# Kernel tuning notes

Measured on AMD Instinct MI355X. Metric: run time of the kernel, lower is better.

Reference implementation:

```python
import jax, jax.numpy as jnp
from jax import lax

D_MODEL = 1024
BATCH = 4
SEQ = 8192
DEPTH = 2
DEC_BATCH = 32
DEC_SEQ = 1
PAST_LEN = 16384

N_A_LAYERS = DEPTH // 2
N_B_LAYERS = DEPTH - N_A_LAYERS
POOL_WINDOWS = (2, 4, 8, 16)
N_POOL_GROUPS = len(POOL_WINDOWS)
POOL_GROUP_DIM = D_MODEL // N_POOL_GROUPS
POOL_BUF = max(POOL_WINDOWS) - 1
D_FF = ((8 * D_MODEL // 3 + 255) // 256) * 256
HEAD_DIM = 128
N_HEADS = D_MODEL // HEAD_DIM
DILATED_GROUPS = ((128, 1), (512, 4), (2048, 16))
N_DIL = len(DILATED_GROUPS)
WINDOW_MAX = max(w for w, _ in DILATED_GROUPS)
ATTN_BLOCK = 128
ROT_DIM = HEAD_DIM // 4
ROPE_THETA = 500000.0
RMS_EPS = 1e-6


def rms_norm(x, g):
    xf = x.astype(jnp.float32)
    y = xf * lax.rsqrt(jnp.mean(xf * xf, axis=-1, keepdims=True) + RMS_EPS)
    return (y * g.astype(jnp.float32)).astype(x.dtype)


def swiglu(x, w_in, w_out):
    gu = x @ w_in
    g, u = jnp.split(gu, 2, axis=-1)
    return (jax.nn.silu(g) * u) @ w_out


def partial_rope(x, pos):
    half = ROT_DIM // 2
    inv_freq = ROPE_THETA ** (-jnp.arange(0, ROT_DIM, 2, dtype=jnp.float32) / ROT_DIM)
    ang = pos.astype(jnp.float32)[:, None] * inv_freq[None, :]
    cos = jnp.cos(ang)[:, None, :]
    sin = jnp.sin(ang)[:, None, :]
    xr = x[..., :ROT_DIM].astype(jnp.float32)
    x1, x2 = xr[..., :half], xr[..., half:]
    rot = jnp.concatenate([x1 * cos - x2 * sin, x2 * cos + x1 * sin], axis=-1)
    return jnp.concatenate([rot.astype(x.dtype), x[..., ROT_DIM:]], axis=-1)


def pool_mixer(u_ext, pos0, w_group, scale, w_o):
    B, n_ext, D = u_ext.shape
    T = n_ext - POOL_BUF
    cs = jnp.cumsum(u_ext.astype(jnp.float32), axis=1)
    cs = jnp.pad(cs, ((0, 0), (1, 0), (0, 0)))
    hi = cs[:, POOL_BUF + 1:]
    cur = u_ext[:, POOL_BUF:].astype(jnp.float32)
    pos = pos0 + jnp.arange(T, dtype=jnp.int32)
    parts = []
    for g, w in enumerate(POOL_WINDOWS):
        c = slice(g * POOL_GROUP_DIM, (g + 1) * POOL_GROUP_DIM)
        lo = lax.slice_in_dim(cs, POOL_BUF + 1 - w, POOL_BUF + 1 - w + T, axis=1)[..., c]
        cnt = jnp.minimum(pos + 1, w).astype(jnp.float32)[None, :, None]
        parts.append((hi[..., c] - lo) / cnt - cur[..., c])
    p = jnp.stack(parts, axis=2).astype(u_ext.dtype)
    z = jnp.einsum('btgc,gcd->btgd', p, w_group).reshape(B, T, D) * scale
    return z @ w_o


def dilated_attn_prompt(q, k, v, window, dil):
    B, S, H, E = q.shape
    sw = window // dil
    L = S // dil
    nb = -(-L // ATTN_BLOCK)
    Lp = nb * ATTN_BLOCK

    def to_sub(a):
        a = a.reshape(B, L, dil, H, E).transpose(0, 2, 1, 3, 4)
        a = jnp.pad(a, ((0, 0), (0, 0), (0, Lp - L), (0, 0), (0, 0)))
        return a.reshape(B, dil, nb, ATTN_BLOCK, H, E)

    def with_prev(a):
        prev = jnp.pad(a, ((0, 0), (0, 0), (1, 0), (0, 0), (0, 0), (0, 0)))[:, :, :nb]
        return jnp.concatenate([prev, a], axis=3)

    qb = to_sub(q)
    kc = with_prev(to_sub(k))
    vc = with_prev(to_sub(v))
    s = jnp.einsum('brnqhe,brnkhe->brnhqk', qb, kc,
                   preferred_element_type=jnp.float32) * (HEAD_DIM ** -0.5)
    blk = jnp.arange(nb)[:, None, None]
    qi = blk * ATTN_BLOCK + jnp.arange(ATTN_BLOCK)[None, :, None]
    kj = (blk - 1) * ATTN_BLOCK + jnp.arange(2 * ATTN_BLOCK)[None, None, :]
    diff = qi - kj
    valid = (diff >= 0) & (diff <= sw) & (kj >= 0)
    s = jnp.where(valid[None, None, :, None], s, -jnp.inf)
    m = jnp.max(s, axis=-1, keepdims=True)
    p = jnp.exp(s - m)
    den = jnp.sum(p, axis=-1, keepdims=True)
    o = jnp.einsum('brnhqk,brnkhe->brnqhe', (p / den).astype(v.dtype), vc)
    lse = (m + jnp.log(den))[..., 0]
    o = o.reshape(B, dil, Lp, H, E)[:, :, :L].transpose(0, 2, 1, 3, 4).reshape(B, S, H, E)
    lse = lse.transpose(0, 1, 2, 4, 3).reshape(B, dil, Lp, H)[:, :, :L]
    lse = lse.transpose(0, 2, 1, 3).reshape(B, S, H)
    return o, lse


def dilated_attn_sample(q, k_ext, v_ext, window, dil):
    B, T, H, E = q.shape
    n_past = k_ext.shape[1] - T
    sw = window // dil
    idx = n_past + jnp.arange(T)[:, None] - dil * jnp.arange(sw + 1)[None, :]
    valid = idx >= 0
    idx = jnp.maximum(idx, 0)
    kg = k_ext[:, idx]
    vg = v_ext[:, idx]
    s = jnp.einsum('bthe,btkhe->bthk', q, kg,
                   preferred_element_type=jnp.float32) * (HEAD_DIM ** -0.5)
    s = jnp.where(valid[None, :, None, :], s, -jnp.inf)
    m = jnp.max(s, axis=-1, keepdims=True)
    p = jnp.exp(s - m)
    den = jnp.sum(p, axis=-1, keepdims=True)
    o = jnp.einsum('bthk,btkhe->bthe', (p / den).astype(v_ext.dtype), vg)
    lse = (m + jnp.log(den))[..., 0]
    return o, lse


def combine_by_denominator(outs, lses):
    a = jax.nn.softmax(jnp.stack(lses, axis=0), axis=0)
    o = jnp.stack(outs, axis=0).astype(jnp.float32)
    return jnp.sum(a[..., None] * o, axis=0)


def trunk(x, pos0, pool_prev, k_past, v_past, p):
    B, T, D = x.shape
    pos = pos0 + jnp.arange(T, dtype=jnp.int32)
    pool_new = []
    k_all = v_all = k_state = v_state = None
    for l in range(DEPTH):
        if l == N_A_LAYERS:
            kv = rms_norm(x, p['kv_norm']) @ p['w_kv']
            k, v = jnp.split(kv, 2, axis=-1)
            k = partial_rope(k.reshape(B, T, N_HEADS, HEAD_DIM), pos)
            v = v.reshape(B, T, N_HEADS, HEAD_DIM)
            if k_past is None:
                k_all, v_all = k, v
                n_keep = min(WINDOW_MAX, T)
            else:
                k_all = jnp.concatenate([k_past.astype(k.dtype), k], axis=1)
                v_all = jnp.concatenate([v_past.astype(v.dtype), v], axis=1)
                n_keep = k_past.shape[1]
            k_state = k_all[:, k_all.shape[1] - n_keep:]
            v_state = v_all[:, v_all.shape[1] - n_keep:]
        x = x + 0.5 * swiglu(rms_norm(x, p['ffn1_norm'][l]), p['ffn1_w_in'][l], p['ffn1_w_out'][l])
        h = rms_norm(x, p['mix_norm'][l])
        if l < N_A_LAYERS:
            prev = jnp.zeros((B, POOL_BUF, D), h.dtype) if pool_prev is None else pool_prev[l].astype(h.dtype)
            u_ext = jnp.concatenate([prev, h], axis=1)
            pool_new.append(u_ext[:, -POOL_BUF:])
            x = x + pool_mixer(u_ext, pos0, p['pool_w_group'][l], p['pool_scale'][l], p['pool_w_o'][l])
        else:
            b = l - N_A_LAYERS
            q = (h @ p['attn_w_q'][b]).reshape(B, T, N_DIL * N_HEADS, HEAD_DIM)
            q = partial_rope(q, pos).reshape(B, T, N_DIL, N_HEADS, HEAD_DIM)
            outs, lses = [], []
            for g, (w, d) in enumerate(DILATED_GROUPS):
                if k_past is None:
                    o, s = dilated_attn_prompt(q[:, :, g], k_all, v_all, w, d)
                else:
                    o, s = dilated_attn_sample(q[:, :, g], k_all, v_all, w, d)
                outs.append(o)
                lses.append(s)
            att = combine_by_denominator(outs, lses).reshape(B, T, N_HEADS * HEAD_DIM).astype(x.dtype)
            x = x + att @ p['attn_w_o'][b]
        x = x + 0.5 * swiglu(rms_norm(x, p['ffn2_norm'][l]), p['ffn2_w_in'][l], p['ffn2_w_out'][l])
    y = rms_norm(x, p['final_norm'])
    return y, jnp.stack(pool_new, axis=0), k_state, v_state


def setup_inputs(seed: int = 0) -> dict:
    key = jax.random.key(seed)
    ks = jax.random.split(key, 24)
    f32 = jnp.float32

    def nrm(k, shape, scale):
        return jax.random.normal(k, shape, f32) * scale

    def gain(k, shape):
        return 1.0 + 0.02 * jax.random.normal(k, shape, f32)

    wb = min(WINDOW_MAX, PAST_LEN)
    qw = N_DIL * N_HEADS * HEAD_DIM
    hw = N_HEADS * HEAD_DIM
    return {
        'x_prompt': nrm(ks[0], (BATCH, SEQ, D_MODEL), 1.0),
        'x_sample': nrm(ks[1], (DEC_BATCH, DEC_SEQ, D_MODEL), 1.0),
        'state_pool': nrm(ks[2], (N_A_LAYERS, DEC_BATCH, POOL_BUF, D_MODEL), 1.0),
        'cache_k': nrm(ks[3], (DEC_BATCH, wb, N_HEADS, HEAD_DIM), 1.0),
        'cache_v': nrm(ks[4], (DEC_BATCH, wb, N_HEADS, HEAD_DIM), 1.0),
        'ffn1_norm': gain(ks[5], (DEPTH, D_MODEL)),
        'ffn1_w_in': nrm(ks[6], (DEPTH, D_MODEL, 2 * D_FF), D_MODEL ** -0.5),
        'ffn1_w_out': nrm(ks[7], (DEPTH, D_FF, D_MODEL), D_FF ** -0.5),
        'mix_norm': gain(ks[8], (DEPTH, D_MODEL)),
        'ffn2_norm': gain(ks[9], (DEPTH, D_MODEL)),
        'ffn2_w_in': nrm(ks[10], (DEPTH, D_MODEL, 2 * D_FF), D_MODEL ** -0.5),
        'ffn2_w_out': nrm(ks[11], (DEPTH, D_FF, D_MODEL), D_FF ** -0.5),
        'pool_w_group': nrm(ks[12], (N_A_LAYERS, N_POOL_GROUPS, POOL_GROUP_DIM, POOL_GROUP_DIM), POOL_GROUP_DIM ** -0.5),
        'pool_scale': gain(ks[13], (N_A_LAYERS, D_MODEL)),
        'pool_w_o': nrm(ks[14], (N_A_LAYERS, D_MODEL, D_MODEL), D_MODEL ** -0.5),
        'kv_norm': gain(ks[15], (D_MODEL,)),
        'w_kv': nrm(ks[16], (D_MODEL, 2 * hw), D_MODEL ** -0.5),
        'attn_w_q': nrm(ks[17], (N_B_LAYERS, D_MODEL, qw), D_MODEL ** -0.5),
        'attn_w_o': nrm(ks[18], (N_B_LAYERS, hw, D_MODEL), hw ** -0.5),
        'final_norm': gain(ks[19], (D_MODEL,)),
    }


def reference(x_prompt, x_sample, state_pool, cache_k, cache_v,
              ffn1_norm, ffn1_w_in, ffn1_w_out, mix_norm, ffn2_norm, ffn2_w_in, ffn2_w_out,
              pool_w_group, pool_scale, pool_w_o, kv_norm, w_kv, attn_w_q, attn_w_o, final_norm):
    params = {
        'ffn1_norm': ffn1_norm, 'ffn1_w_in': ffn1_w_in, 'ffn1_w_out': ffn1_w_out,
        'mix_norm': mix_norm,
        'ffn2_norm': ffn2_norm, 'ffn2_w_in': ffn2_w_in, 'ffn2_w_out': ffn2_w_out,
        'pool_w_group': pool_w_group, 'pool_scale': pool_scale, 'pool_w_o': pool_w_o,
        'kv_norm': kv_norm, 'w_kv': w_kv, 'attn_w_q': attn_w_q, 'attn_w_o': attn_w_o,
        'final_norm': final_norm,
    }
    past_len = PAST_LEN
    y_prompt, pool_p, k_p, v_p = trunk(x_prompt, 0, None, None, None, params)
    y_sample, pool_s, k_s, v_s = trunk(x_sample, past_len, state_pool, cache_k, cache_v, params)
    return (y_prompt, y_sample, pool_p, pool_s, k_p, v_p, k_s, v_s)
```

## Files before the change

### kernel.hip

```cpp
#include <hip/hip_runtime.h>
#include <hip/hip_cooperative_groups.h>
#include <cstdio>
#include <cstdint>
namespace cg = cooperative_groups;

#define LAS __attribute__((address_space(3)))
#if defined(__HIP_DEVICE_COMPILE__)
#define GAS __attribute__((address_space(1)))
#else
#define GAS
#endif
typedef unsigned short bf16_t;
typedef short bf16x8 __attribute__((ext_vector_type(8)));
typedef short s16x4 __attribute__((ext_vector_type(4)));
typedef float f32x4 __attribute__((ext_vector_type(4)));
typedef float f32x2 __attribute__((ext_vector_type(2)));
typedef unsigned u32x4 __attribute__((ext_vector_type(4)));
typedef unsigned u32x2 __attribute__((ext_vector_type(2)));

constexpr int D = 1024, FF = 2816, NB = 4, SEQ = 8192, MP = NB * SEQ  , NS = 32  ;
constexpr int MT = MP + 256;
constexpr int MV = MP + NS;
constexpr int NH = 8, HD = 128, WMAX = 2048, PB = 15;
constexpr int NQ = 3 * D;
// ... 26 lines not shown
constexpr size_t WS_VB = WS_KB + (size_t)MT * D * 2;
constexpr size_t WS_QB = WS_VB + (size_t)MT * D * 2;
constexpr size_t WS_OG = WS_QB + (size_t)MT * NQ * 2;
constexpr size_t WS_END = WS_OG + (size_t)3 * MT * D * 2;

constexpr int LDS_BYTES = 147456;

struct Params {
    const float* in[20];
    float* out;
    unsigned char* ws;
    double invf[16];
};

__device__ __forceinline__ unsigned cvt_pk_bf16(float lo, float hi) { unsigned r; asm volatile("v_cvt_pk_bf16_f32 %0, %1, %2" : "=v"(r) : "v"(lo), "v"(hi)); return r; }
__device__ __forceinline__ float bf2f(unsigned short b) { return __uint_as_float((unsigned)b << 16); }
__device__ __forceinline__ float wave_sum(float v) {
#pragma unroll
    for (int o = 1; o < 64; o <<= 1) v += __shfl_xor(v, o);
    return v;
}
__device__ __forceinline__ float wave_max(float v) {
#pragma unroll
    for (int o = 1; o < 64; o <<= 1) v = fmaxf(v, __shfl_xor(v, o));
    return v;
}

namespace pg8 {
constexpr int BM = 256, BK = 64, HALF = 128, HTB = HALF * BK * 2, STAGE_BYTES = 8 * HTB, NXCD = 8, WGM = 8;
__host__ __device__ __forceinline__ int lds_byte(int r, int c) { const int st = (r >> 4) * 2 + (c >> 5), rr = r & 15, cc = c & 31, ob = rr * 64 + cc * 2; return st * 1024 + (ob ^ (((ob >> 9) & 1) << 5)); }
__host__ __device__ __forceinline__ void stage_rc(int b, int& R, int& C) { const int st = b / 1024, sb = b % 1024, swz = sb ^ (((sb >> 9) & 1) << 5); R = (st >> 1) * 16 + swz / 64; C = (st & 1) * 32 + (swz % 64) / 2; }
__host__ __device__ __forceinline__ int perm32(int rho) { const int n = rho >> 4, i = rho & 15; return 8 * (i >> 2) + 4 * n + (i & 3); }

struct Unit { int pm, pn; };
struct Gemm { const GAS bf16_t* A; const GAS bf16_t* Bt; int M, N, K, lda, acol; };

struct StaticOrder {
    int nM, nN, nwg, G, c;
    __device__ void init(int M, int N, int G_, int c_) { nM = M / BM; nN = N / BM; nwg = nM * nN; G = G_; c = c_; }
    __device__ bool next(int i, Unit& u) const {
        const long L = (long)i * G + c; if (L >= nwg) return false;
        int wgid = (int)L; { const int q = nwg / NXCD, r = nwg % NXCD, xcd = wgid % NXCD, off = wgid / NXCD; wgid = (xcd < r ? xcd * (q + 1) : r * (q + 1) + (xcd - r) * q) + off; }
        const int nig = WGM * nN, gid = wgid / nig, fm = gid * WGM, gsz = (nM - fm) < WGM ? (nM - fm) : WGM;
        u.pm = fm + ((wgid % nig) % gsz); u.pn = (wgid % nig) / gsz; return true;
    }
};

template <class Epi>
__device__ __forceinline__ void gemm_phase(LAS unsigned char* lds, const Gemm g, const StaticOrder& S, const Epi& E) {
    const bool PERMR = E.perm();
    const int tid = threadIdx.x, wid = __builtin_amdgcn_readfirstlane(tid >> 6), lane = tid & 63, wr = wid >> 2, wc = wid & 3, fr = lane & 15, fq = lane >> 4;
    const int K = g.K, nt = K / BK;
    unsigned voffA[2], voffB[2];
#pragma unroll
    for (int i = 0; i < 2; ++i) { int R, C; stage_rc(tid * 16 + i * 8192, R, C); const int Rb = PERMR ? ((R & ~31) + perm32(R & 31)) : R;
        voffA[i] = (unsigned)(R * g.lda + C) * 2u; voffB[i] = (unsigned)(Rb * K + C) * 2u; }
    const size_t kstep = (size_t)(BK * 2);
    const size_t hstepA = (size_t)HALF * g.lda * 2, hstepB = (size_t)HALF * K * 2;
    const unsigned ldsw = (unsigned)wid * 1024u;
    const int aoff = lds_byte(wr * 64 + fr, fq * 8), boff = lds_byte(wc * 32 + fr, fq * 8);
#define PG8_SA(b, h) (((b) * 2 + (h)) * HTB)
#define PG8_SB(b, h) ((4 + (b) * 2 + (h)) * HTB)
#define PG8_STAGE(bufoff, gbase, voff) do { _Pragma("unroll") for (int _i = 0; _i < 2; ++_i) \
        __builtin_amdgcn_global_load_lds((const unsigned*)((const char*)(gbase) + (voff)[_i]), (LAS unsigned*)(lds + (bufoff) + ldsw + _i * 8192), 16, 0, 0); } while (0)
#define PG8_LDA(dst, b, h) do { _Pragma("unroll") for (int m = 0; m < 4; ++m) _Pragma("unroll") for (int k = 0; k < 2; ++k) dst[m][k] = *(const LAS bf16x8*)(lds + PG8_SA(b, h) + aoff + m * 2048 + k * 1024); } while (0)
#define PG8_LDB(dst, b, h) do { _Pragma("unroll") for (int n = 0; n < 2; ++n) _Pragma("unroll") for (int k = 0; k < 2; ++k) dst[n][k] = *(const LAS bf16x8*)(lds + PG8_SB(b, h) + boff + n * 2048 + k * 1024); } while (0)
#define PG8_MMA(ai, bj, At, Bt) do { __builtin_amdgcn_s_setprio(1); _Pragma("unroll") for (int m = 0; m < 4; ++m) _Pragma("unroll") for (int n = 0; n < 2; ++n) _Pragma("unroll") for (int k = 0; k < 2; ++k) \
        acc[ai][bj][m][n] = __builtin_amdgcn_mfma_f32_16x16x32_bf16(Bt[n][k], At[m][k], acc[ai][bj][m][n], 0, 0, 0); __builtin_amdgcn_s_setprio(0); } while (0)
#define PG8_WAIT_V(n) asm volatile("s_waitcnt vmcnt(" #n ")" ::: "memory")
#define PG8_WAIT_L(n) asm volatile("s_waitcnt lgkmcnt(" #n ")" ::: "memory")
#define PG8_BAR __builtin_amdgcn_s_barrier()
#define PG8_SCHED __builtin_amdgcn_sched_barrier(0)
    Unit cur, nxt; int ui = 0;
    if (!S.next(0, cur)) return;
    f32x4 acc[2][2][4][2];
#pragma unroll
    for (int a = 0; a < 2; ++a)
// ... 37 lines not shown
#pragma unroll
            for (int b = 0; b < 2; ++b)
#pragma unroll
                for (int m = 0; m < 4; ++m)
#pragma unroll
                    for (int n = 0; n < 2; ++n) acc[a][b][m][n] = (f32x4){0.f, 0.f, 0.f, 0.f};
        cur = nxt; cA = nA; cB = nB; ++ui;
        if (wr == 1) PG8_BAR;
    }
    PG8_WAIT_V(0);
    PG8_BAR;
#undef PG8_SA
#undef PG8_SB
#undef PG8_STAGE
#undef PG8_LDA
#undef PG8_LDB
#undef PG8_MMA
#undef PG8_WAIT_V
#undef PG8_WAIT_L
#undef PG8_BAR
#undef PG8_SCHED
}
}
using pg8::Unit;

__device__ __forceinline__ float row_rs(const GAS float* ssq, int row, int fq) {
    const f32x4 v = *(const GAS f32x4*)(ssq + (size_t)row * 16 + fq * 4);
    float s = (v[0] + v[1]) + (v[2] + v[3]);
    s += __shfl_xor(s, 16); s += __shfl_xor(s, 32);
    return rsqrtf(s * (1.0f / D) + RMS_EPS);
}
__device__ __forceinline__ float silu_mul(float g, float u) { const float e = __builtin_amdgcn_exp2f(-g * 1.4426950408889634f); return g * __builtin_amdgcn_rcpf(1.0f + e) * u; }

struct EpiAll {
    int kind;
    GAS void* p0; GAS void* p1; GAS float* ssq; const GAS float* rope; GAS float* out; float alpha;
    __device__ __forceinline__ bool perm() const { return kind < 3 || kind == 5; }
    template <int NAI, int NM>
    __device__ __forceinline__ void swiglu(const f32x4 (&acc)[2][2][4][2], const Unit& u, int wr, int wc, int fr, int fq) const {
        GAS bf16_t* O = (GAS bf16_t*)p0;
        const int row0 = u.pm * 256 + wr * 64 + fr, col0 = u.pn * 128 + wc * 32 + 8 * fq;
#pragma unroll
        for (int ai = 0; ai < NAI; ++ai)
#pragma unroll
            for (int m = 0; m < NM; ++m) {
                const int row = row0 + ai * 128 + m * 16; const float r = row_rs(ssq, row, fq);
                const float r2 = r * r, cneg = r * -1.4426950408889634f;
                float o[8];
#pragma unroll
                for (int n = 0; n < 2; ++n)
#pragma unroll
                    for (int e = 0; e < 4; ++e) { const float g = acc[ai][0][m][n][e], uu = acc[ai][1][m][n][e];
                        o[n * 4 + e] = (g * uu) * r2 * __builtin_amdgcn_rcpf(1.0f + __builtin_amdgcn_exp2f(g * cneg)); }
                u32x4 w; w.x = cvt_pk_bf16(o[0], o[1]); w.y = cvt_pk_bf16(o[2], o[3]); w.z = cvt_pk_bf16(o[4], o[5]); w.w = cvt_pk_bf16(o[6], o[7]);
                *(GAS u32x4*)(O + (size_t)row * FF + col0) = w;
            }
    }
    template <bool FINAL, int NAI, int NM>
    __device__ __forceinline__ void res(const f32x4 (&acc)[2][2][4][2], const Unit& u, int wr, int wc, int fr, int fq) const {
        GAS float* X = (GAS float*)p0; GAS bf16_t* XB = (GAS bf16_t*)p1;
        const int row0 = u.pm * 256 + wr * 64 + fr, col0 = u.pn * 256 + wc * 32 + 8 * fq;
#pragma unroll
        for (int ai = 0; ai < NAI; ++ai)
#pragma unroll
            for (int m = 0; m < NM; ++m) {
                const int row = row0 + ai * 128 + m * 16; float ss = 0.f;
#pragma unroll
                for (int bj = 0; bj < 2; ++bj) {
                    GAS bf16_t* px = XB + (size_t)row * D + col0 + bj * 128;
                    const u32x4 ob = *(const GAS u32x4*)px;
                    const f32x4 b0 = (f32x4){__uint_as_float(ob.x << 16), __uint_as_float(ob.x & 0xffff0000u), __uint_as_float(ob.y << 16), __uint_as_float(ob.y & 0xffff0000u)};
                    const f32x4 b1 = (f32x4){__uint_as_float(ob.z << 16), __uint_as_float(ob.z & 0xffff0000u), __uint_as_float(ob.w << 16), __uint_as_float(ob.w & 0xffff0000u)};
                    const f32x4 v0 = b0 + acc[ai][bj][m][0] * alpha, v1 = b1 + acc[ai][bj][m][1] * alpha;
                    ss += (v0[0] * v0[0] + v0[1] * v0[1]) + (v0[2] * v0[2] + v0[3] * v0[3]) + (v1[0] * v1[0] + v1[1] * v1[1]) + (v1[2] * v1[2] + v1[3] * v1[3]);
                    if (FINAL) { GAS float* pf = X + (size_t)row * D + col0 + bj * 128; *(GAS f32x4*)pf = v0; *(GAS f32x4*)(pf + 4) = v1; }
                    else { u32x4 w; w.x = cvt_pk_bf16(v0[0], v0[1]); w.y = cvt_pk_bf16(v0[2], v0[3]); w.z = cvt_pk_bf16(v1[0], v1[1]); w.w = cvt_pk_bf16(v1[2], v1[3]); *(GAS u32x4*)px = w; }
                }
                ss += __shfl_xor(ss, 16); ss += __shfl_xor(ss, 32);
                if (fq == 0) ssq[(size_t)row * 16 + u.pn * 4 + wc] = ss;
            }
    }
    template <int NAI, int NM>
    __device__ __forceinline__ void store(const f32x4 (&acc)[2][2][4][2], const Unit& u, int wr, int wc, int fr, int fq) const {
        GAS bf16_t* O = (GAS bf16_t*)p0;
        const int row0 = u.pm * 256 + wr * 64 + fr, col0 = u.pn * 256 + wc * 32 + 8 * fq;
#pragma unroll
        for (int ai = 0; ai < NAI; ++ai)
#pragma unroll
            for (int m = 0; m < NM; ++m) {
// ... 42 lines not shown
    }
    template <int NAI, int NM>
    __device__ __forceinline__ void run(const f32x4 (&acc)[2][2][4][2], const Unit& u, int wr, int wc, int fr, int fq) const {
        if (kind == 0) swiglu<NAI, NM>(acc, u, wr, wc, fr, fq);
        else if (kind == 1) res<false, NAI, NM>(acc, u, wr, wc, fr, fq);
        else if (kind == 5) res<true, NAI, NM>(acc, u, wr, wc, fr, fq);
        else if (kind == 2) store<NAI, NM>(acc, u, wr, wc, fr, fq);
        else if (kind == 3) kvq<false, NAI, NM>(acc, u, wr, wc, fr, fq);
        else kvq<true, NAI, NM>(acc, u, wr, wc, fr, fq);
    }
    __device__ __forceinline__ void operator()(const f32x4 (&acc)[2][2][4][2], const Unit& u, int wr, int wc, int fr, int fq) const { run<2, 4>(acc, u, wr, wc, fr, fq); }
};

__device__ __forceinline__ void skinny_item(LAS unsigned char* lds, const pg8::Gemm g, const EpiAll& E, int item) {
    int t_ = threadIdx.x; asm volatile("" : "+v"(t_));
    const int tid = t_, lane = tid & 63, wave = __builtin_amdgcn_readfirstlane(tid >> 6), fr = lane & 15, fq = lane >> 4;
    const int pn = item >> 2, wc = item & 3, K = g.K, ksp = K >> 3, steps = ksp >> 5;
    const bool perm = E.perm();
    const GAS bf16_t* ap[2]; const GAS bf16_t* bp[2][2];
#pragma unroll
    for (int m = 0; m < 2; ++m) ap[m] = g.A + (size_t)(MP + 16 * m + fr) * g.lda + (size_t)pn * g.acol + wave * ksp + 8 * fq;
#pragma unroll
    for (int bj = 0; bj < 2; ++bj)
#pragma unroll
        for (int n = 0; n < 2; ++n) { const int rloc = perm ? (8 * (fr >> 2) + 4 * n + (fr & 3)) : (16 * n + fr);
            bp[bj][n] = g.Bt + (size_t)(256 * pn + 128 * bj + 32 * wc + rloc) * K + wave * ksp + 8 * fq; }
    f32x4 acc[2][2][4][2];
#pragma unroll
    for (int bj = 0; bj < 2; ++bj)
#pragma unroll
        for (int m = 0; m < 2; ++m)
#pragma unroll
            for (int n = 0; n < 2; ++n) acc[0][bj][m][n] = (f32x4){0.f, 0.f, 0.f, 0.f};
    for (int s0 = 0; s0 < steps; s0 += 6) {
        bf16x8 a[6][2], b[6][2][2];
#pragma unroll
        for (int t = 0; t < 6; ++t) { const int s = (s0 + t < steps) ? s0 + t : steps - 1;
#pragma unroll
            for (int m = 0; m < 2; ++m) a[t][m] = *(const GAS bf16x8*)(ap[m] + 32 * s);
#pragma unroll
            for (int bj = 0; bj < 2; ++bj)
#pragma unroll
                for (int n = 0; n < 2; ++n) b[t][bj][n] = *(const GAS bf16x8*)(bp[bj][n] + 32 * s); }
#pragma unroll
        for (int t = 0; t < 6; ++t) if (s0 + t < steps) {
#pragma unroll
            for (int bj = 0; bj < 2; ++bj)
#pragma unroll
                for (int m = 0; m < 2; ++m)
#pragma unroll
                    for (int n = 0; n < 2; ++n) acc[0][bj][m][n] = __builtin_amdgcn_mfma_f32_16x16x32_bf16(b[t][bj][n], a[t][m], acc[0][bj][m][n], 0, 0, 0);
        }
    }
    LAS f32x4* red = (LAS f32x4*)lds;
#pragma unroll
    for (int bj = 0; bj < 2; ++bj)
#pragma unroll
        for (int m = 0; m < 2; ++m)
#pragma unroll
            for (int n = 0; n < 2; ++n) red[(wave * 8 + (bj * 4 + m * 2 + n)) * 64 + lane] = acc[0][bj][m][n];
    __syncthreads();
    if (wave == 0) {
#pragma unroll
        for (int bj = 0; bj < 2; ++bj)
#pragma unroll
            for (int m = 0; m < 2; ++m)
#pragma unroll
                for (int n = 0; n < 2; ++n) { f32x4 s = red[(bj * 4 + m * 2 + n) * 64 + lane];
#pragma unroll
                    for (int w = 1; w < 8; ++w) s += red[(w * 8 + (bj * 4 + m * 2 + n)) * 64 + lane];
                    acc[0][bj][m][n] = s; }
        Unit u; u.pm = MP / 256; u.pn = pn;
        E.run<1, 2>(acc, u, 0, wc, fr, fq);
    }
    __syncthreads();
}
__device__ __forceinline__ void transpose_item(const float* W, int K, int N, bf16_t* WT, int dst_row0, int k0, int n0, LAS float* scr, int lane, const float* kgain, const float* ngain) {
    { f32x4 v[8];
#pragma unroll
      for (int i = 0; i < 8; ++i) { const int kk = 8 * i + (lane >> 3); v[i] = *(const GAS f32x4*)(W + (size_t)(k0 + kk) * N + n0 + 4 * (lane & 7)); }
#pragma unroll
      for (int i = 0; i < 8; ++i) { const int kk = 8 * i + (lane >> 3); const float kg = kgain ? kgain[k0 + kk] : 1.0f; LAS float* d = scr + kk * 33 + 4 * (lane & 7);
          d[0] = v[i][0] * kg; d[1] = v[i][1] * kg; d[2] = v[i][2] * kg; d[3] = v[i][3] * kg; } }
    asm volatile("s_waitcnt lgkmcnt(0)" ::: "memory");
    const int c = lane & 7;
#pragma unroll
    for (int j = 0; j < 4; ++j) { const int n = (lane >> 3) + 8 * j; const LAS float* s = scr + (8 * c) * 33 + n; const float ng = ngain ? ngain[n0 + n] : 1.0f;
        u32x4 o; o.x = cvt_pk_bf16(s[0 * 33] * ng, s[1 * 33] * ng); o.y = cvt_pk_bf16(s[2 * 33] * ng, s[3 * 33] * ng); o.z = cvt_pk_bf16(s[4 * 33] * ng, s[5 * 33] * ng); o.w = cvt_pk_bf16(s[6 * 33] * ng, s[7 * 33] * ng);
        *(GAS u32x4*)(WT + (size_t)(dst_row0 + n) * K + k0 + 8 * c) = o; }
    asm volatile("s_waitcnt lgkmcnt(0)" ::: "memory");
}
__device__ __forceinline__ void transpose_matrix(const float* W, int K, int N, bf16_t* WT, int mode, const float* kgain, const float* ngain, LAS float* scr, int gw, int NGW, int lane) {
    const int nblk = N / 32, items = (K / 64) * nblk;
    for (int it = gw; it < items; it += NGW) {
        const int kb = it / nblk, nb = it % nblk, k0 = 64 * kb, n0 = 32 * nb;
        int dr = n0;
        if (mode == 1) { if (n0 < FF) dr = 256 * (n0 / 128) + (n0 % 128); else { const int f = n0 - FF; dr = 256 * (f / 128) + 128 + (f % 128); } }
        transpose_item(W, K, N, WT, dr, k0, n0, scr, lane, kgain, ngain);
    }
}
__device__ __forceinline__ void sincos_d(double x, double& s, double& c) {
    const double kq = rint(x * 0.63661977236758134308);
    double r = fma(-kq, 1.57079632679489655800e+00, x); r = fma(-kq, 6.12323399573676603587e-17, r);
    const double r2 = r * r;
    const double sp = r * (1.0 + r2 * (-1.0 / 6 + r2 * (1.0 / 120 + r2 * (-1.0 / 5040 + r2 * (1.0 / 362880 + r2 * (-1.0 / 39916800 + r2 * (1.0 / 6227020800.0 + r2 * (-1.0 / 1307674368000.0))))))));
// ... 78 lines not shown
constexpr int NGEMM = 13;
__device__ __forceinline__ GAS unsigned char* ldp(LAS unsigned char* lds, int i) {
    const LAS unsigned* t = (const LAS unsigned*)(lds + TAB_OFF) + 2 * i;
    const unsigned lo = __builtin_amdgcn_readfirstlane(t[0]), hi = __builtin_amdgcn_readfirstlane(t[1]);
    return (GAS unsigned char*)(((unsigned long long)hi << 32) | lo);
}

#define XBAR_ST_OFF (TAB_OFF + 2048)
#define GRID_BAR() do { XcdBarrier b_; b_.bar = (unsigned*)ldp(lds, 21); b_.x = xb_xcc_id(); b_.st = (volatile LAS unsigned*)(lds + XBAR_ST_OFF); xcd_barrier(b_); } while (0)
__global__ void __launch_bounds__(512, 2) yoco_fwd(Params P) {
    extern __shared__ __attribute__((aligned(16))) unsigned char lds_raw[];
    LAS unsigned char* lds = (LAS unsigned char*)lds_raw;
    cg::grid_group grid = cg::this_grid();
    const int tid = threadIdx.x, lane = tid & 63, wave = __builtin_amdgcn_readfirstlane(tid >> 6);
    const int G = gridDim.x, bx = blockIdx.x;
    const size_t WIN_E = (size_t)2 * FF * D, WOUT_E = (size_t)D * FF;

    if (tid == 0) { ((volatile LAS unsigned*)(lds + XBAR_ST_OFF))[0] = 0u; ((volatile LAS unsigned*)(lds + XBAR_ST_OFF))[1] = 0u; }
    (void)xcd_barrier_post((unsigned*)P.ws, (volatile LAS unsigned*)(lds + XBAR_ST_OFF));
    if (tid == 0) {
        LAS unsigned long long* pt = (LAS unsigned long long*)(lds + TAB_OFF);
#define PT(i) pt[i] = (unsigned long long)P.in[i]
        PT(0); PT(1); PT(2); PT(3); PT(4); PT(5); PT(6); PT(7); PT(8); PT(9); PT(10); PT(11); PT(12); PT(13); PT(14); PT(15); PT(16); PT(17); PT(18); PT(19);
#undef PT
        pt[20] = (unsigned long long)P.out; pt[21] = (unsigned long long)P.ws;
        const unsigned long long w = (unsigned long long)P.ws;
        LAS GD* gd = (LAS GD*)(lds + TAB_OFF + 256);
        const unsigned long long XBp = w + WS_XB, ACTp = w + WS_ACT, XFp = w + WS_XF, PBp = w + WS_PB, ZBp = w + WS_ZB;
#define SETG(i, A_, B_, P0_, P1_, N_, K_, LDA_, AC_, KIND_, SYNC_, AL_) do { LAS unsigned long long* q_ = (LAS unsigned long long*)(gd + (i)); q_[0] = (A_); q_[1] = (B_); q_[2] = (P0_); q_[3] = (P1_); LAS int* r_ = (LAS int*)(q_ + 4); r_[0] = (N_); r_[1] = (K_); r_[2] = (LDA_); r_[3] = (AC_); r_[4] = (KIND_); r_[5] = (SYNC_); ((LAS float*)r_)[6] = (AL_); r_[7] = 0; } while (0)
        SETG(0, XBp, w + WS_WIN, ACTp, 0ull, 2 * FF, D, D, 0, 0, 1, 0.f);
        SETG(1, ACTp, w + WS_WOUT, XFp, XBp, D, FF, FF, 0, 1, 1, 0.5f);
        SETG(2, PBp, w + WS_WPG, ZBp, 0ull, D, 256, D, 256, 2, 1, 0.f);
        SETG(3, ZBp, w + WS_WPO, XFp, XBp, D, D, D, 0, 1, 1, 1.0f);
        SETG(4, XBp, w + WS_WIN + WIN_BYTES, ACTp, 0ull, 2 * FF, D, D, 0, 0, 1, 0.f);
        SETG(5, ACTp, w + WS_WOUT + WOUT_BYTES, XFp, XBp, D, FF, FF, 0, 1, 1, 0.5f);
        SETG(6, XBp, w + WS_WKV, w + WS_KB, w + WS_VB, 2 * D, D, D, 0, 3, 0, 0.f);
        SETG(7, XBp, w + WS_WIN + 2 * WIN_BYTES, ACTp, 0ull, 2 * FF, D, D, 0, 0, 1, 0.f);
        SETG(8, ACTp, w + WS_WOUT + 2 * WOUT_BYTES, XFp, XBp, D, FF, FF, 0, 1, 1, 0.5f);
        SETG(9, XBp, w + WS_WQ, w + WS_QB, 0ull, NQ, D, D, 0, 4, 1, 0.f);
        SETG(10, PBp, w + WS_WO, XFp, XBp, D, D, D, 0, 1, 1, 1.0f);
        SETG(11, XBp, w + WS_WIN + 3 * WIN_BYTES, ACTp, 0ull, 2 * FF, D, D, 0, 0, 1, 0.f);
        SETG(12, ACTp, w + WS_WOUT + 3 * WOUT_BYTES, XFp, XBp, D, FF, FF, 0, 1, 1, 0.5f);
#undef SETG
    }
    __syncthreads();

    {
        const int gw = bx * 8 + wave, NGW = G * 8;
        const size_t gtid = (size_t)bx * 512 + tid, GT = (size_t)G * 512;
        GAS unsigned char* ws = (GAS unsigned char*)P.ws;
        GAS bf16_t* Win = (GAS bf16_t*)(ws + WS_WIN); GAS bf16_t* Wout = (GAS bf16_t*)(ws + WS_WOUT); GAS bf16_t* Wpg = (GAS bf16_t*)(ws + WS_WPG);
        LAS float* scr = (LAS float*)(lds + wave * 16384);
        transpose_matrix(P.in[6], D, 2 * FF, Win, 1, P.in[5], nullptr, scr, gw, NGW, lane);
        transpose_matrix(P.in[10], D, 2 * FF, Win + WIN_E, 1, P.in[9], nullptr, scr, gw, NGW, lane);
        transpose_matrix(P.in[6] + WIN_E, D, 2 * FF, Win + 2 * WIN_E, 1, P.in[5] + D, nullptr, scr, gw, NGW, lane);
        transpose_matrix(P.in[10] + WIN_E, D, 2 * FF, Win + 3 * WIN_E, 1, P.in[9] + D, nullptr, scr, gw, NGW, lane);
        transpose_matrix(P.in[7], FF, D, Wout, 0, nullptr, nullptr, scr, gw, NGW, lane);
        transpose_matrix(P.in[11], FF, D, Wout + WOUT_E, 0, nullptr, nullptr, scr, gw, NGW, lane);
        transpose_matrix(P.in[7] + WOUT_E, FF, D, Wout + 2 * WOUT_E, 0, nullptr, nullptr, scr, gw, NGW, lane);
        transpose_matrix(P.in[11] + WOUT_E, FF, D, Wout + 3 * WOUT_E, 0, nullptr, nullptr, scr, gw, NGW, lane);
        for (int gi = 0; gi < 4; ++gi) transpose_matrix(P.in[12] + (size_t)gi * 65536, 256, 256, Wpg + (size_t)gi * 65536, 0, nullptr, P.in[13] + gi * 256, scr, gw, NGW, lane);
        transpose_matrix(P.in[14], D, D, (GAS bf16_t*)(ws + WS_WPO), 0, nullptr, nullptr, scr, gw, NGW, lane);
        transpose_matrix(P.in[16], D, 2 * D, (GAS bf16_t*)(ws + WS_WKV), 0, P.in[15], nullptr, scr, gw, NGW, lane);
        transpose_matrix(P.in[17], D, NQ, (GAS bf16_t*)(ws + WS_WQ), 0, P.in[8] + D, nullptr, scr, gw, NGW, lane);
        transpose_matrix(P.in[18], D, D, (GAS bf16_t*)(ws + WS_WO), 0, nullptr, nullptr, scr, gw, NGW, lane);
        {
            const GAS float* x_prompt = (const GAS float*)P.in[0]; const GAS float* x_sample = (const GAS float*)P.in[1];
            GAS bf16_t* XB = (GAS bf16_t*)(ws + WS_XB); GAS float* ssq = (GAS float*)(ws + WS_SSQ);
            for (int row = gw; row < MV; row += NGW) {
                f32x4 v[4];
                if (row < MV) { const f32x4* xr = (const GAS f32x4*)(row < MP ? x_prompt + (size_t)row * D : x_sample + (size_t)(row - MP) * D) + lane;
#pragma unroll
                    for (int j = 0; j < 4; ++j) v[j] = xr[64 * j]; }
                else {
#pragma unroll
                    for (int j = 0; j < 4; ++j) v[j] = (f32x4){0.f, 0.f, 0.f, 0.f}; }
                float s = 0.f;
#pragma unroll
                for (int j = 0; j < 4; ++j) s += (v[j][0] * v[j][0] + v[j][1] * v[j][1]) + (v[j][2] * v[j][2] + v[j][3] * v[j][3]);
                s = wave_sum(s);
                u32x2* bo = (GAS u32x2*)(XB + (size_t)row * D) + lane;
#pragma unroll
                for (int j = 0; j < 4; ++j) { u32x2 w; w.x = cvt_pk_bf16(v[j][0], v[j][1]); w.y = cvt_pk_bf16(v[j][2], v[j][3]); bo[64 * j] = w; }
                if (lane < 16) ssq[(size_t)row * 16 + lane] = lane == 0 ? s : 0.f;
            }
        }
        {
            GAS float* rope = (GAS float*)(ws + WS_ROPE);
            for (size_t i = gtid; i < (size_t)(SEQ + 1) * 16; i += GT) {
                const int pi = (int)(i >> 4), fi = (int)(i & 15); const double pos = pi < SEQ ? (double)pi : 16384.0;
                double iv = P.invf[0];
#define IV(k) if (fi == k) iv = P.invf[k]
                IV(1); IV(2); IV(3); IV(4); IV(5); IV(6); IV(7); IV(8); IV(9); IV(10); IV(11); IV(12); IV(13); IV(14); IV(15);
#undef IV
                double s, c; sincos_d(pos * iv, s, c);
                rope[(size_t)pi * 32 + fi] = (float)c; rope[(size_t)pi * 32 + 16 + fi] = (float)s;
            }
        }
        {
            constexpr unsigned per_b = (unsigned)(WMAX - 1) * D / 4, full_b = (unsigned)WMAX * D / 4;
            constexpr unsigned tot = 2u * NS * per_b;
            const GAS f32x4* sk = (const GAS f32x4*)P.in[3]; const GAS f32x4* sv = (const GAS f32x4*)P.in[4];
            GAS f32x4* dk = (GAS f32x4*)(P.out + O_CKS); GAS f32x4* dv = (GAS f32x4*)(P.out + O_CVS);
            const unsigned GTu = (unsigned)GT;
            for (unsigned j0 = (unsigned)gtid; j0 < tot; j0 += 8u * GTu) {
                f32x4 v[8];
#pragma unroll
                for (int q = 0; q < 8; ++q) { const unsigned j = j0 + (unsigned)q * GTu; if (j < tot) { const unsigned ck = j / per_b, r = j - ck * per_b, b = ck >> 1;
                        const GAS f32x4* s = ((ck & 1) ? sv : sk) + (size_t)b * full_b + (D / 4) + r; v[q] = __builtin_nontemporal_load(s); } }
#pragma unroll
                for (int q = 0; q < 8; ++q) { const unsigned j = j0 + (unsigned)q * GTu; if (j < tot) { const unsigned ck = j / per_b, r = j - ck * per_b, b = ck >> 1;
                        GAS f32x4* d = ((ck & 1) ? dv : dk) + (size_t)b * full_b + r; __builtin_nontemporal_store(v[q], d); } }
            }
        }
    }
    if (G == 0x7fffffff) grid.sync();
    GRID_BAR();

    for (int gi = 0; gi < NGEMM; ++gi) {
        if (gi == 2) {
            int t_ = threadIdx.x; asm volatile("" : "+v"(t_)); const int tid = t_, lane = tid & 63, wave = __builtin_amdgcn_readfirstlane(tid >> 6); (void)lane; (void)wave;
            GAS unsigned char* ws = ldp(lds, 21); GAS float* out = (GAS float*)ldp(lds, 20);
            const GAS float* mix_norm = (const GAS float*)ldp(lds, 8); const GAS float* state_pool = (const GAS float*)ldp(lds, 2);
            const GAS float* ssq = (const GAS float*)(ws + WS_SSQ); const GAS bf16_t* XB = (const GAS bf16_t*)(ws + WS_XB); GAS bf16_t* PBUF = (GAS bf16_t*)(ws + WS_PB);
#define LDH(r_) ({ const u32x2 q_ = *(const GAS u32x2*)(XB + (size_t)(r_) * D + 4 * cq); (f32x4){__uint_as_float(q_.x << 16), __uint_as_float(q_.x & 0xffff0000u), __uint_as_float(q_.y << 16), __uint_as_float(q_.y & 0xffff0000u)}; })
            LAS float* rr = (LAS float*)lds;
            for (int unit = bx; unit < MP / 64 + NS; unit += G) {
                __syncthreads();
                if (unit < MP / 64) {
                    const int R0 = unit * 64, b = R0 >> 13, t0 = R0 & (SEQ - 1);
                    if (tid < 80) { const int tt = tid - 16; float r = 0.f;
                        if (t0 + tt >= 0) { const GAS float* sp = ssq + (size_t)(R0 + tt) * 16; float s = 0.f;
#pragma unroll
                            for (int j = 0; j < 16; ++j) s += sp[j];
                            r = rsqrtf(s * (1.0f / D) + RMS_EPS); }
                        rr[tid] = r; }
                    __syncthreads();
                    const int cq = tid & 255, half = tid >> 8, gq = cq >> 6, w = 2 << gq;
                    const f32x4 gm = *(const GAS f32x4*)(mix_norm + 4 * cq);
                    const int s0 = half * 32;
                    f32x4 win = (f32x4){0.f, 0.f, 0.f, 0.f};
                    for (int i = 1; i < w; ++i) { const int tt = s0 - i; if (t0 + tt >= 0) win += LDH(R0 + tt) * rr[tt + 16] * gm; }
#pragma unroll 8
                    for (int tt = s0; tt < s0 + 32; ++tt) {
                        const f32x4 hc = LDH(R0 + tt) * rr[tt + 16] * gm;
// ... 214 lines not shown
            GRID_BAR();
            {
                int t_ = threadIdx.x; asm volatile("" : "+v"(t_)); const int tid = t_, lane = tid & 63, wave = __builtin_amdgcn_readfirstlane(tid >> 6); (void)lane; (void)wave;
                GAS unsigned char* ws = ldp(lds, 21);
                const GAS bf16_t* OG = (const GAS bf16_t*)(ws + WS_OG); const GAS float* lse = (const GAS float*)(ws + WS_LSE); GAS bf16_t* PBUF = (GAS bf16_t*)(ws + WS_PB);
                const size_t gtid = (size_t)bx * 512 + tid, GT = (size_t)G * 512;
                for (size_t i = gtid; i < (size_t)MP * 128; i += GT) {
                    const size_t row = i >> 7; const int ch = (int)(i & 127), h = ch >> 4;
                    const float l0 = lse[((size_t)0 * MT + row) * 8 + h], l1 = lse[((size_t)1 * MT + row) * 8 + h], l2 = lse[((size_t)2 * MT + row) * 8 + h];
                    const float m = fmaxf(l0, fmaxf(l1, l2));
                    float w0 = __builtin_amdgcn_exp2f(l0 - m), w1 = __builtin_amdgcn_exp2f(l1 - m), w2 = __builtin_amdgcn_exp2f(l2 - m);
                    const float inv = 1.0f / (w0 + w1 + w2); w0 *= inv; w1 *= inv; w2 *= inv;
                    const u32x4 a = *(const GAS u32x4*)(OG + ((size_t)0 * MT + row) * D + ch * 8), bb = *(const GAS u32x4*)(OG + ((size_t)1 * MT + row) * D + ch * 8), c = *(const GAS u32x4*)(OG + ((size_t)2 * MT + row) * D + ch * 8);
                    u32x4 o;
#pragma unroll
                    for (int e = 0; e < 4; ++e) {
                        const float lo = w0 * __uint_as_float(a[e] << 16) + w1 * __uint_as_float(bb[e] << 16) + w2 * __uint_as_float(c[e] << 16);
                        const float hi = w0 * __uint_as_float(a[e] & 0xffff0000u) + w1 * __uint_as_float(bb[e] & 0xffff0000u) + w2 * __uint_as_float(c[e] & 0xffff0000u);
                        o[e] = cvt_pk_bf16(lo, hi);
                    }
                    *(GAS u32x4*)(PBUF + row * D + ch * 8) = o;
                }
            }
            GRID_BAR();
        }
        {
            const LAS unsigned* wv = (const LAS unsigned*)(lds + TAB_OFF + 256 + gi * 64);
            unsigned v[16];
#pragma unroll
            for (int j = 0; j < 16; ++j) v[j] = __builtin_amdgcn_readfirstlane(wv[j]);
#define U64(a, b) (((unsigned long long)(b) << 32) | (a))
            pg8::Gemm g{(const GAS bf16_t*)U64(v[0], v[1]), (const GAS bf16_t*)U64(v[2], v[3]), MP, (int)v[8], (int)v[9], (int)v[10], (int)v[11]};
            GAS unsigned char* ws = ldp(lds, 21);
            EpiAll E{(int)v[12], (GAS void*)U64(v[4], v[5]), (GAS void*)U64(v[6], v[7]), (GAS float*)(ws + WS_SSQ), (const GAS float*)(ws + WS_ROPE), (GAS float*)ldp(lds, 20), __uint_as_float(v[14])};
#undef U64
            { const int item = G - 1 - bx; if (item < (g.N >> 6)) skinny_item(lds, g, E, item); }
            pg8::StaticOrder S; S.init(MP, g.N, G, bx);
            pg8::gemm_phase(lds, g, S, E);
            if (v[13]) GRID_BAR();
        }
    }
    {
        int t_ = threadIdx.x; asm volatile("" : "+v"(t_)); const int tid = t_, lane = tid & 63, wave = __builtin_amdgcn_readfirstlane(tid >> 6);
        GAS unsigned char* ws = ldp(lds, 21); GAS float* out = (GAS float*)ldp(lds, 20); const GAS float* final_norm = (const GAS float*)ldp(lds, 19);
        const GAS float* ssq = (const GAS float*)(ws + WS_SSQ); const GAS bf16_t* XB = (const GAS bf16_t*)(ws + WS_XB);
        const int gw = bx * 8 + wave, NGW = G * 8;
        const GAS f32x4* gn = (const GAS f32x4*)final_norm + lane;
        const f32x4 g0 = gn[0], g1 = gn[64], g2 = gn[128], g3 = gn[192];
#pragma unroll 2
        for (int row = gw; row < MV; row += NGW) {
            const f32x4 s4 = *(const GAS f32x4*)(ssq + (size_t)row * 16 + 4 * (lane & 3));
            float s = (s4[0] + s4[1]) + (s4[2] + s4[3]); s += __shfl_xor(s, 1); s += __shfl_xor(s, 2);
            const float r = rsqrtf(s * (1.0f / D) + RMS_EPS);
            const GAS u32x2* xr = (const GAS u32x2*)(XB + (size_t)row * D) + lane;
            GAS f32x4* yo = (GAS f32x4*)(out + (size_t)row * D) + lane;
            const u32x2 q0 = xr[0], q1 = xr[64], q2 = xr[128], q3 = xr[192];
#define UNPK(q_) ((f32x4){__uint_as_float((q_).x << 16), __uint_as_float((q_).x & 0xffff0000u), __uint_as_float((q_).y << 16), __uint_as_float((q_).y & 0xffff0000u)})
            __builtin_nontemporal_store(UNPK(q0) * r * g0, yo); __builtin_nontemporal_store(UNPK(q1) * r * g1, yo + 64);
            __builtin_nontemporal_store(UNPK(q2) * r * g2, yo + 128); __builtin_nontemporal_store(UNPK(q3) * r * g3, yo + 192);
#undef UNPK
        }
    }
}

extern "C" void kernel_launch(void* const* d_in, const int* in_sizes, int n_in, void* d_out, int out_size, void* d_ws, size_t ws_size, hipStream_t stream) {
    static int grid = 0;
    if (grid == 0) {
// ... 22 lines not shown
```

Before: 3.441 ms.

## Overlap decode KV-cache copy with SwiGLU GEMM epilogues; simplify skinny GEMM loop

Removes the standalone prologue pass that copied the decode-sample K/V cache (shifting by one row) and spreads that copy across the SwiGLU up-projection GEMM epilogues. Each tile loads six chunks before its epilogue math and stores them afterwards, using the alpha field as a phase index so the four SwiGLU GEMMs cover the whole copy. The aim is to hide the memory-bound copy behind compute-bound GEMM work instead of running it serially. The skinny-item GEMM loop also changes from a 6-step batched prefetch to a plain loop with unroll 4. This raises register pressure in the epilogue and adds an extra LDS table read plus address math per tile.

```diff
diff --git a/kernel.hip b/kernel.hip
--- a/kernel.hip
+++ b/kernel.hip
@@ -82,7 +82,7 @@
 __host__ __device__ __forceinline__ void stage_rc(int b, int& R, int& C) { const int st = b / 1024, sb = b % 1024, swz = sb ^ (((sb >> 9) & 1) << 5); R = (st >> 1) * 16 + swz / 64; C = (st & 1) * 32 + (swz % 64) / 2; }
 __host__ __device__ __forceinline__ int perm32(int rho) { const int n = rho >> 4, i = rho & 15; return 8 * (i >> 2) + 4 * n + (i & 3); }
 
-struct Unit { int pm, pn; };
+struct Unit { int pm, pn, ui; };
 struct Gemm { const GAS bf16_t* A; const GAS bf16_t* Bt; int M, N, K, lda, acol; };
 
 struct StaticOrder {
@@ -92,7 +92,7 @@
         const long L = (long)i * G + c; if (L >= nwg) return false;
         int wgid = (int)L; { const int q = nwg / NXCD, r = nwg % NXCD, xcd = wgid % NXCD, off = wgid / NXCD; wgid = (xcd < r ? xcd * (q + 1) : r * (q + 1) + (xcd - r) * q) + off; }
         const int nig = WGM * nN, gid = wgid / nig, fm = gid * WGM, gsz = (nM - fm) < WGM ? (nM - fm) : WGM;
-        u.pm = fm + ((wgid % nig) % gsz); u.pn = (wgid % nig) / gsz; return true;
+        u.pm = fm + ((wgid % nig) % gsz); u.pn = (wgid % nig) / gsz; u.ui = i; return true;
     }
 };
 
@@ -196,14 +196,32 @@
 }
 __device__ __forceinline__ float silu_mul(float g, float u) { const float e = __builtin_amdgcn_exp2f(-g * 1.4426950408889634f); return g * __builtin_amdgcn_rcpf(1.0f + e) * u; }
 
+constexpr int TAB_OFF_C = 131072;
 struct EpiAll {
     int kind;
     GAS void* p0; GAS void* p1; GAS float* ssq; const GAS float* rope; GAS float* out; float alpha;
+    LAS unsigned char* ldsb;
     __device__ __forceinline__ bool perm() const { return kind < 3 || kind == 5; }
     template <int NAI, int NM>
     __device__ __forceinline__ void swiglu(const f32x4 (&acc)[2][2][4][2], const Unit& u, int wr, int wc, int fr, int fq) const {
         GAS bf16_t* O = (GAS bf16_t*)p0;
         const int row0 = u.pm * 256 + wr * 64 + fr, col0 = u.pn * 128 + wc * 32 + 8 * fq;
+        f32x4 cpv[6]; GAS f32x4* cpd[6];
+        if (NAI == 2) {
+            constexpr unsigned per_b = (unsigned)(WMAX - 1) * D / 4, full_b = (unsigned)WMAX * D / 4, tot = 2u * NS * per_b;
+            const LAS unsigned* t = (const LAS unsigned*)(ldsb + TAB_OFF_C);
+            const unsigned long long pk = ((unsigned long long)(unsigned)__builtin_amdgcn_readfirstlane(t[7]) << 32) | (unsigned long long)(unsigned)__builtin_amdgcn_readfirstlane(t[6]);
+            const unsigned long long pv = ((unsigned long long)(unsigned)__builtin_amdgcn_readfirstlane(t[9]) << 32) | (unsigned long long)(unsigned)__builtin_amdgcn_readfirstlane(t[8]);
+            const GAS f32x4* sk = (const GAS f32x4*)pk; const GAS f32x4* sv = (const GAS f32x4*)pv;
+            GAS f32x4* dk = (GAS f32x4*)(out + O_CKS); GAS f32x4* dv = (GAS f32x4*)(out + O_CVS);
+            const unsigned Gn = gridDim.x, upw = (128u * 22u + Gn - 1u) / Gn;
+            const unsigned chunk = ((unsigned)alpha * upw + (unsigned)u.ui) * Gn + blockIdx.x;
+#pragma unroll
+            for (int k = 0; k < 6; ++k) { unsigned j = chunk * 3072u + threadIdx.x + 512u * (unsigned)k; const bool ok = j < tot; j = ok ? j : 0u;
+                const unsigned ck = j / per_b, r = j - ck * per_b, b = ck >> 1;
+                cpv[k] = __builtin_nontemporal_load(((ck & 1) ? sv : sk) + (size_t)b * full_b + (D / 4) + r);
+                cpd[k] = ok ? ((ck & 1) ? dv : dk) + (size_t)b * full_b + r : (GAS f32x4*)nullptr; }
+        }
 #pragma unroll
         for (int ai = 0; ai < NAI; ++ai)
 #pragma unroll
@@ -219,6 +237,10 @@
                 u32x4 w; w.x = cvt_pk_bf16(o[0], o[1]); w.y = cvt_pk_bf16(o[2], o[3]); w.z = cvt_pk_bf16(o[4], o[5]); w.w = cvt_pk_bf16(o[6], o[7]);
                 *(GAS u32x4*)(O + (size_t)row * FF + col0) = w;
             }
+        if (NAI == 2) {
+#pragma unroll
+            for (int k = 0; k < 6; ++k) if (cpd[k]) __builtin_nontemporal_store(cpv[k], cpd[k]);
+        }
     }
     template <bool FINAL, int NAI, int NM>
     __device__ __forceinline__ void res(const f32x4 (&acc)[2][2][4][2], const Unit& u, int wr, int wc, int fr, int fq) const {
@@ -327,25 +349,21 @@
         for (int m = 0; m < 2; ++m)
 #pragma unroll
             for (int n = 0; n < 2; ++n) acc[0][bj][m][n] = (f32x4){0.f, 0.f, 0.f, 0.f};
-    for (int s0 = 0; s0 < steps; s0 += 6) {
-        bf16x8 a[6][2], b[6][2][2];
-#pragma unroll
-        for (int t = 0; t < 6; ++t) { const int s = (s0 + t < steps) ? s0 + t : steps - 1;
-#pragma unroll
-            for (int m = 0; m < 2; ++m) a[t][m] = *(const GAS bf16x8*)(ap[m] + 32 * s);
-#pragma unroll
-            for (int bj = 0; bj < 2; ++bj)
-#pragma unroll
-                for (int n = 0; n < 2; ++n) b[t][bj][n] = *(const GAS bf16x8*)(bp[bj][n] + 32 * s); }
-#pragma unroll
-        for (int t = 0; t < 6; ++t) if (s0 + t < steps) {
-#pragma unroll
-            for (int bj = 0; bj < 2; ++bj)
-#pragma unroll
-                for (int m = 0; m < 2; ++m)
-#pragma unroll
-                    for (int n = 0; n < 2; ++n) acc[0][bj][m][n] = __builtin_amdgcn_mfma_f32_16x16x32_bf16(b[t][bj][n], a[t][m], acc[0][bj][m][n], 0, 0, 0);
-        }
+#pragma unroll 4
+    for (int s = 0; s < steps; ++s) {
+        bf16x8 a[2], b[2][2];
+#pragma unroll
+        for (int m = 0; m < 2; ++m) a[m] = *(const GAS bf16x8*)(ap[m] + 32 * s);
+#pragma unroll
+        for (int bj = 0; bj < 2; ++bj)
+#pragma unroll
+            for (int n = 0; n < 2; ++n) b[bj][n] = *(const GAS bf16x8*)(bp[bj][n] + 32 * s);
+#pragma unroll
+        for (int bj = 0; bj < 2; ++bj)
+#pragma unroll
+            for (int m = 0; m < 2; ++m)
+#pragma unroll
+                for (int n = 0; n < 2; ++n) acc[0][bj][m][n] = __builtin_amdgcn_mfma_f32_16x16x32_bf16(b[bj][n], a[m], acc[0][bj][m][n], 0, 0, 0);
     }
     LAS f32x4* red = (LAS f32x4*)lds;
 #pragma unroll
@@ -365,7 +383,7 @@
 #pragma unroll
                     for (int w = 1; w < 8; ++w) s += red[(w * 8 + (bj * 4 + m * 2 + n)) * 64 + lane];
                     acc[0][bj][m][n] = s; }
-        Unit u; u.pm = MP / 256; u.pn = pn;
+        Unit u; u.pm = MP / 256; u.pn = pn; u.ui = 0;
         E.run<1, 2>(acc, u, 0, wc, fr, fq);
     }
     __syncthreads();
@@ -510,14 +528,14 @@
         SETG(1, ACTp, w + WS_WOUT, XFp, XBp, D, FF, FF, 0, 1, 1, 0.5f);
         SETG(2, PBp, w + WS_WPG, ZBp, 0ull, D, 256, D, 256, 2, 1, 0.f);
         SETG(3, ZBp, w + WS_WPO, XFp, XBp, D, D, D, 0, 1, 1, 1.0f);
-        SETG(4, XBp, w + WS_WIN + WIN_BYTES, ACTp, 0ull, 2 * FF, D, D, 0, 0, 1, 0.f);
+        SETG(4, XBp, w + WS_WIN + WIN_BYTES, ACTp, 0ull, 2 * FF, D, D, 0, 0, 1, 1.f);
         SETG(5, ACTp, w + WS_WOUT + WOUT_BYTES, XFp, XBp, D, FF, FF, 0, 1, 1, 0.5f);
         SETG(6, XBp, w + WS_WKV, w + WS_KB, w + WS_VB, 2 * D, D, D, 0, 3, 0, 0.f);
-        SETG(7, XBp, w + WS_WIN + 2 * WIN_BYTES, ACTp, 0ull, 2 * FF, D, D, 0, 0, 1, 0.f);
+        SETG(7, XBp, w + WS_WIN + 2 * WIN_BYTES, ACTp, 0ull, 2 * FF, D, D, 0, 0, 1, 2.f);
         SETG(8, ACTp, w + WS_WOUT + 2 * WOUT_BYTES, XFp, XBp, D, FF, FF, 0, 1, 1, 0.5f);
         SETG(9, XBp, w + WS_WQ, w + WS_QB, 0ull, NQ, D, D, 0, 4, 1, 0.f);
         SETG(10, PBp, w + WS_WO, XFp, XBp, D, D, D, 0, 1, 1, 1.0f);
-        SETG(11, XBp, w + WS_WIN + 3 * WIN_BYTES, ACTp, 0ull, 2 * FF, D, D, 0, 0, 1, 0.f);
+        SETG(11, XBp, w + WS_WIN + 3 * WIN_BYTES, ACTp, 0ull, 2 * FF, D, D, 0, 0, 1, 3.f);
         SETG(12, ACTp, w + WS_WOUT + 3 * WOUT_BYTES, XFp, XBp, D, FF, FF, 0, 1, 1, 0.5f);
 #undef SETG
     }
@@ -573,22 +591,6 @@
 #undef IV
                 double s, c; sincos_d(pos * iv, s, c);
                 rope[(size_t)pi * 32 + fi] = (float)c; rope[(size_t)pi * 32 + 16 + fi] = (float)s;
-            }
-        }
-        {
-            constexpr unsigned per_b = (unsigned)(WMAX - 1) * D / 4, full_b = (unsigned)WMAX * D / 4;
-            constexpr unsigned tot = 2u * NS * per_b;
-            const GAS f32x4* sk = (const GAS f32x4*)P.in[3]; const GAS f32x4* sv = (const GAS f32x4*)P.in[4];
-            GAS f32x4* dk = (GAS f32x4*)(P.out + O_CKS); GAS f32x4* dv = (GAS f32x4*)(P.out + O_CVS);
-            const unsigned GTu = (unsigned)GT;
-            for (unsigned j0 = (unsigned)gtid; j0 < tot; j0 += 8u * GTu) {
-                f32x4 v[8];
-#pragma unroll
-                for (int q = 0; q < 8; ++q) { const unsigned j = j0 + (unsigned)q * GTu; if (j < tot) { const unsigned ck = j / per_b, r = j - ck * per_b, b = ck >> 1;
-                        const GAS f32x4* s = ((ck & 1) ? sv : sk) + (size_t)b * full_b + (D / 4) + r; v[q] = __builtin_nontemporal_load(s); } }
-#pragma unroll
-                for (int q = 0; q < 8; ++q) { const unsigned j = j0 + (unsigned)q * GTu; if (j < tot) { const unsigned ck = j / per_b, r = j - ck * per_b, b = ck >> 1;
-                        GAS f32x4* d = ((ck & 1) ? dv : dk) + (size_t)b * full_b + r; __builtin_nontemporal_store(v[q], d); } }
             }
         }
     }
@@ -869,7 +871,7 @@
 #define U64(a, b) (((unsigned long long)(b) << 32) | (a))
             pg8::Gemm g{(const GAS bf16_t*)U64(v[0], v[1]), (const GAS bf16_t*)U64(v[2], v[3]), MP, (int)v[8], (int)v[9], (int)v[10], (int)v[11]};
             GAS unsigned char* ws = ldp(lds, 21);
-            EpiAll E{(int)v[12], (GAS void*)U64(v[4], v[5]), (GAS void*)U64(v[6], v[7]), (GAS float*)(ws + WS_SSQ), (const GAS float*)(ws + WS_ROPE), (GAS float*)ldp(lds, 20), __uint_as_float(v[14])};
+            EpiAll E{(int)v[12], (GAS void*)U64(v[4], v[5]), (GAS void*)U64(v[6], v[7]), (GAS float*)(ws + WS_SSQ), (const GAS float*)(ws + WS_ROPE), (GAS float*)ldp(lds, 20), __uint_as_float(v[14]), lds};
 #undef U64
             { const int item = G - 1 - bx; if (item < (g.N >> 6)) skinny_item(lds, g, E, item); }
             pg8::StaticOrder S; S.init(MP, g.N, G, bx);
```

After: 3.358 ms. 2.4% less time.
